# Performance work log

Hardware: AMD Instinct MI355X
Metric: run time of the kernel (lower is better)

The kernel has to match this reference:

```python
import math
import jax
import jax.numpy as jnp
from jax import lax
import numpy as np

D_MODEL = 2048
BATCH = 2
SEQ = 16384
DEPTH = 2

HEAD_DIM = 64
NSA_HEADS = 16
NSA_KV_HEADS = 2
NSA_HPG = NSA_HEADS // NSA_KV_HEADS
CMP_LEN = 32
CMP_STRIDE = 16
CMP_HIDDEN = 128
SLC_BLOCK = 64
N_SELECT = 16
NSA_WINDOW = 512
FORCE_BONUS = 1e4
SWA_HEADS = 16
SWA_KV_HEADS = 2
SWA_HPG = SWA_HEADS // SWA_KV_HEADS
SWA_WINDOW = 128
REL_BUCKETS = 32
REL_EXACT = 16
REL_MAX_DIST = 2048
PEER_HEADS = 8
PEER_NKEYS = 128
PEER_EXPERTS = PEER_NKEYS * PEER_NKEYS
PEER_QDIM = 256
PEER_TOPK = 16
PEER_CHUNK = 128

Q_BLOCK = 128
NEG = -1e30
RMS_EPS = 1e-6
NSA_Q_W = NSA_HEADS * HEAD_DIM
NSA_KV_W = NSA_KV_HEADS * HEAD_DIM
NSA_GATE_W = NSA_HEADS * 3
SWA_Q_W = SWA_HEADS * HEAD_DIM
SWA_KV_W = SWA_KV_HEADS * HEAD_DIM
MIX_WIDTH = NSA_Q_W + SWA_Q_W
PROJ_SPLITS = (NSA_Q_W, NSA_KV_W, NSA_KV_W, NSA_KV_W, NSA_KV_W, NSA_KV_W, NSA_KV_W, NSA_GATE_W, SWA_Q_W, SWA_KV_W, SWA_KV_W)
PROJ_WIDTH = sum(PROJ_SPLITS)
SLC_OFFSETS = (-1, 0, 1, 2, 3)
SLC_WEIGHTS = (1.0, 2.0, 2.0, 2.0, 1.0)


def rmsnorm(x, g):
    xf = x.astype(jnp.float32)
    y = xf * lax.rsqrt(jnp.mean(xf * xf, axis=-1, keepdims=True) + RMS_EPS)
    return (y * g.astype(jnp.float32)).astype(x.dtype)


def rel_bucket(dist):
    d = jnp.maximum(dist, 0)
    n_log = REL_BUCKETS - REL_EXACT
    large = REL_EXACT + (jnp.log(jnp.maximum(d, 1).astype(jnp.float32) / REL_EXACT)
                         / math.log(REL_MAX_DIST / REL_EXACT) * n_log).astype(jnp.int32)
    large = jnp.minimum(large, REL_BUCKETS - 1)
    return jnp.where(d < REL_EXACT, d, large)


def masked_softmax(logits, valid):
    p = jax.nn.softmax(jnp.where(valid, logits, NEG), axis=-1)
    return jnp.where(valid, p, 0.0)


def compress(k, pos, w1, w2):
    B, S, G, Dh = k.shape
    chunks = k.reshape(B, S // CMP_STRIDE, CMP_STRIDE, G, Dh)
    blocks = jnp.concatenate([chunks[:, :-1], chunks[:, 1:]], axis=2)
    blocks = blocks + pos[None, None, :, None, :]
    flat = jnp.moveaxis(blocks, 3, 2).reshape(B, blocks.shape[1], G, CMP_LEN * Dh)
    return jax.nn.gelu(flat @ w1) @ w2


def hybrid_mixer(xn, w_in, cmp_pos_k, cmp_w1_k, cmp_w2_k, cmp_pos_v, cmp_w1_v, cmp_w2_v,
                 sinks, rel_bias, w_out):
    B, S, _ = xn.shape
    f32 = jnp.float32
    GA, GB = NSA_KV_HEADS, SWA_KV_HEADS
    NS = S // SLC_BLOCK
    n_sel = min(N_SELECT, NS)
    scale = HEAD_DIM ** -0.5
    offs = [int(c) for c in np.cumsum(PROJ_SPLITS)[:-1]]
    (q_a, kc, vc, ks, vs, kw, vw, gate_a, q_b, k_b, v_b) = jnp.split(xn @ w_in, offs, axis=-1)

    q_a = q_a.reshape(B, S, GA, NSA_HPG, HEAD_DIM)
    q_b = q_b.reshape(B, S, GB, SWA_HPG, HEAD_DIM)
    gate_a = jax.nn.sigmoid(gate_a).reshape(B, S, GA, NSA_HPG, 3)
    kc_c = compress(kc.reshape(B, S, GA, HEAD_DIM), cmp_pos_k, cmp_w1_k, cmp_w2_k)
    vc_c = compress(vc.reshape(B, S, GA, HEAD_DIM), cmp_pos_v, cmp_w1_v, cmp_w2_v)
    n_cmp = kc_c.shape[1]
    cmp_end = jnp.arange(n_cmp) * CMP_STRIDE + CMP_LEN - 1
    ks_blk = ks.reshape(B, NS, SLC_BLOCK, GA, HEAD_DIM).transpose(0, 3, 1, 2, 4)
    vs_blk = vs.reshape(B, NS, SLC_BLOCK, GA, HEAD_DIM).transpose(0, 3, 1, 2, 4)
    pad_a = ((0, 0), (NSA_WINDOW, 0), (0, 0), (0, 0))
    kw_pad = jnp.pad(kw.reshape(B, S, GA, HEAD_DIM), pad_a)
    vw_pad = jnp.pad(vw.reshape(B, S, GA, HEAD_DIM), pad_a)
    pad_b = ((0, 0), (SWA_WINDOW, 0), (0, 0), (0, 0))
    kb_pad = jnp.pad(k_b.reshape(B, S, GB, HEAD_DIM), pad_b)
    vb_pad = jnp.pad(v_b.reshape(B, S, GB, HEAD_DIM), pad_b)

    bias_a = rel_bias[:, :NSA_HEADS].reshape(REL_BUCKETS, GA, NSA_HPG).astype(f32)
    bias_b = rel_bias[:, NSA_HEADS:].reshape(REL_BUCKETS, GB, SWA_HPG).astype(f32)
    sink = sinks.astype(f32).reshape(1, GB, SWA_HPG, 1, 1)
    b_idx = jnp.arange(B)[:, None, None, None]
    g_idx = jnp.arange(GA)[None, :, None, None]
    blk_ids = jnp.arange(NS)
    slc_tok = jnp.arange(SLC_BLOCK)

    def token_bias(table, dist):
        return table[rel_bucket(dist)].transpose(2, 3, 0, 1)

    def query_block(i):
        q0 = i * Q_BLOCK
        pos_q = q0 + jnp.arange(Q_BLOCK)
        qa = lax.dynamic_slice_in_dim(q_a, q0, Q_BLOCK, axis=1)
        dt = qa.dtype

        dist_c = pos_q[:, None] - cmp_end[None, :]
        lg_c = jnp.einsum('bqghd,bcgd->bghqc', qa, kc_c, preferred_element_type=f32) * scale
        p_cmp = masked_softmax(lg_c + token_bias(bias_a, dist_c), dist_c >= 0)
        o_cmp = jnp.einsum('bghqc,bcgd->bqghd', p_cmp.astype(dt), vc_c)

        imp = jnp.pad(p_cmp.sum(axis=2), ((0, 0), (0, 0), (0, 0), (1, 1)))
        imp_s = jnp.zeros(imp.shape[:-1] + (NS,), f32)
        for r, w in zip(SLC_OFFSETS, SLC_WEIGHTS):
            imp_s = imp_s + w * imp[..., r + 1: r + 2 + 4 * (NS - 1): 4]
        cb = pos_q[:, None] // SLC_BLOCK
        j = blk_ids[None, :]
        forced = (j == 0) | (j == cb) | (j == cb - 1)
        score = jnp.where(j > cb, NEG, imp_s + jnp.where(forced, FORCE_BONUS, 0.0))
        _, sel = lax.top_k(score, n_sel)
        ks_g = ks_blk[b_idx, g_idx, sel].reshape(B, GA, Q_BLOCK, n_sel * SLC_BLOCK, HEAD_DIM)
        vs_g = vs_blk[b_idx, g_idx, sel].reshape(B, GA, Q_BLOCK, n_sel * SLC_BLOCK, HEAD_DIM)
        kpos = (sel[..., None] * SLC_BLOCK + slc_tok).reshape(B, GA, Q_BLOCK, n_sel * SLC_BLOCK)
        dist_s = pos_q[:, None] - kpos
        bias_s = jnp.moveaxis(bias_a[rel_bucket(dist_s), g_idx], -1, 2)
        lg_s = jnp.einsum('bqghd,bgqkd->bghqk', qa, ks_g, preferred_element_type=f32) * scale
        p_s = masked_softmax(lg_s + bias_s, (dist_s >= 0)[:, :, None])
        o_slc = jnp.einsum('bghqk,bgqkd->bqghd', p_s.astype(dt), vs_g)

        La = Q_BLOCK + NSA_WINDOW
        kwin = lax.dynamic_slice_in_dim(kw_pad, q0, La, axis=1)
        vwin = lax.dynamic_slice_in_dim(vw_pad, q0, La, axis=1)
        kpos_w = q0 - NSA_WINDOW + jnp.arange(La)
        dist_w = pos_q[:, None] - kpos_w[None, :]
        valid_w = (dist_w >= 0) & (dist_w < NSA_WINDOW) & (kpos_w[None, :] >= 0)
        lg_w = jnp.einsum('bqghd,blgd->bghql', qa, kwin, preferred_element_type=f32) * scale
        p_w = masked_softmax(lg_w + token_bias(bias_a, dist_w), valid_w)
        o_win = jnp.einsum('bghql,blgd->bqghd', p_w.astype(dt), vwin)

        g = lax.dynamic_slice_in_dim(gate_a, q0, Q_BLOCK, axis=1)
        o_a = g[..., 0:1] * o_cmp + g[..., 1:2] * o_slc + g[..., 2:3] * o_win

        qb = lax.dynamic_slice_in_dim(q_b, q0, Q_BLOCK, axis=1)
        Lb = Q_BLOCK + SWA_WINDOW
        kbw = lax.dynamic_slice_in_dim(kb_pad, q0, Lb, axis=1)
        vbw = lax.dynamic_slice_in_dim(vb_pad, q0, Lb, axis=1)
        kpos_b = q0 - SWA_WINDOW + jnp.arange(Lb)
        dist_b = pos_q[:, None] - kpos_b[None, :]
        valid_b = (dist_b >= 0) & (dist_b < SWA_WINDOW) & (kpos_b[None, :] >= 0)
        lg_b = jnp.einsum('bqghd,blgd->bghql', qb, kbw, preferred_element_type=f32) * scale
        lg_b = jnp.where(valid_b, lg_b + token_bias(bias_b, dist_b), NEG)
        m = jnp.maximum(lg_b.max(axis=-1, keepdims=True), sink)
        e = jnp.exp(lg_b - m)
        p_b = e / (e.sum(axis=-1, keepdims=True) + jnp.exp(sink - m))
        o_b = jnp.einsum('bghql,blgd->bqghd', p_b.astype(dt), vbw)

        return jnp.concatenate([o_a.reshape(B, Q_BLOCK, NSA_Q_W),
                                o_b.reshape(B, Q_BLOCK, SWA_Q_W)], axis=-1)

    out = lax.map(query_block, jnp.arange(S // Q_BLOCK))
    out = out.transpose(1, 0, 2, 3).reshape(B, S, MIX_WIDTH)
    return out @ w_out


def peer(xn, wq, subkeys, u, v):
    B, S, D = xn.shape
    T = B * S
    xt = xn.reshape(T, D)
    q = (xt @ wq).reshape(T, PEER_HEADS, 2, PEER_QDIM // 2).astype(jnp.float32)
    s1 = jnp.einsum('thd,nd->thn', q[:, :, 0], subkeys[0].astype(jnp.float32))
    s2 = jnp.einsum('thd,nd->thn', q[:, :, 1], subkeys[1].astype(jnp.float32))
    v1, i1 = lax.top_k(s1, PEER_TOPK)
    v2, i2 = lax.top_k(s2, PEER_TOPK)
    cand = (v1[..., :, None] + v2[..., None, :]).reshape(T, PEER_HEADS, PEER_TOPK * PEER_TOPK)
    sc, ci = lax.top_k(cand, PEER_TOPK)
    e1 = jnp.take_along_axis(i1, ci // PEER_TOPK, axis=-1)
    e2 = jnp.take_along_axis(i2, ci % PEER_TOPK, axis=-1)
    idx = e1 * PEER_NKEYS + e2
    gate = jax.nn.softmax(sc, axis=-1).astype(xn.dtype)
    n_ch = T // PEER_CHUNK

    def chunk(args):
        xc, ic, gc = args
        h = jax.nn.gelu(jnp.einsum('cd,chkd->chk', xc, u[ic]))
        return jnp.einsum('chk,chkd->cd', gc * h, v[ic])

    out = lax.map(chunk, (xt.reshape(n_ch, PEER_CHUNK, D),
                          idx.reshape(n_ch, PEER_CHUNK, PEER_HEADS, PEER_TOPK),
                          gate.reshape(n_ch, PEER_CHUNK, PEER_HEADS, PEER_TOPK)))
    return out.reshape(B, S, D)


def setup_inputs(seed: int = 0) -> dict:
    key = jax.random.key(seed)
    ks = jax.random.split(key, 18)

    def nrm(k, shape, s):
        return jax.random.normal(k, shape, jnp.float32) * s

    return {
        'x': nrm(ks[0], (BATCH, SEQ, D_MODEL), 1.0),
        'attn_norm': 1.0 + nrm(ks[1], (DEPTH, D_MODEL), 0.02),
        'w_in': nrm(ks[2], (DEPTH, D_MODEL, PROJ_WIDTH), D_MODEL ** -0.5),
        'cmp_pos_k': nrm(ks[3], (DEPTH, CMP_LEN, HEAD_DIM), 0.1),
        'cmp_w1_k': nrm(ks[4], (DEPTH, CMP_LEN * HEAD_DIM, CMP_HIDDEN), (CMP_LEN * HEAD_DIM) ** -0.5),
        'cmp_w2_k': nrm(ks[5], (DEPTH, CMP_HIDDEN, HEAD_DIM), CMP_HIDDEN ** -0.5),
        'cmp_pos_v': nrm(ks[6], (DEPTH, CMP_LEN, HEAD_DIM), 0.1),
        'cmp_w1_v': nrm(ks[7], (DEPTH, CMP_LEN * HEAD_DIM, CMP_HIDDEN), (CMP_LEN * HEAD_DIM) ** -0.5),
        'cmp_w2_v': nrm(ks[8], (DEPTH, CMP_HIDDEN, HEAD_DIM), CMP_HIDDEN ** -0.5),
        'sinks': nrm(ks[9], (DEPTH, SWA_HEADS), 0.5),
        'w_out': nrm(ks[10], (DEPTH, MIX_WIDTH, D_MODEL), MIX_WIDTH ** -0.5),
        'ffn_norm': 1.0 + nrm(ks[11], (DEPTH, D_MODEL), 0.02),
        'peer_wq': nrm(ks[12], (DEPTH, D_MODEL, PEER_HEADS * PEER_QDIM), D_MODEL ** -0.5),
# ... rest of the reference not shown
```

## Files before the change

### kernel.hip

```cpp
#include <hip/hip_runtime.h>
#include <cstdio>
#include <cstdint>
__device__ __forceinline__ int opaque_tid() { int t = threadIdx.x; asm volatile("" : "+v"(t)); return t; }
namespace pg8 {
#define PG8_LAS __attribute__((address_space(3)))
typedef unsigned short bf16_t;
typedef short bf16x8 __attribute__((ext_vector_type(8)));
typedef float f32x4 __attribute__((ext_vector_type(4)));
typedef unsigned u32x4 __attribute__((ext_vector_type(4)));
constexpr int BM = 256, BK = 64, HALF = 128, HTB = HALF * BK * 2  , STAGE_BYTES = 8 * HTB, NXCD = 8, WGM = 8;

__host__ __device__ __forceinline__ int lds_byte(int r, int c) { const int st = (r >> 4) * 2 + (c >> 5), rr = r & 15, cc = c & 31, ob = rr * 64 + cc * 2; return st * 1024 + (ob ^ (((ob >> 9) & 1) << 5)); }
__host__ __device__ __forceinline__ void stage_rc(int b, int& R, int& C) { const int st = b / 1024, sb = b % 1024, swz = sb ^ (((sb >> 9) & 1) << 5); R = (st >> 1) * 16 + swz / 64; C = (st & 1) * 32 + (swz % 64) / 2; }
__host__ __device__ __forceinline__ int perm32(int rho) { const int n = rho >> 4, i = rho & 15; return 8 * (i >> 2) + 4 * n + (i & 3); }

struct Unit { int pm, pn; };
struct Gemm { const bf16_t* A; const bf16_t* Bt; int M, N, K; };

struct StaticOrder {
    int nM, nN, nwg, G, c;
    __host__ __device__ void init(int M, int N, int G_, int c_) { nM = M / BM; nN = N / BM; nwg = nM * nN; G = G_; c = c_; }
    __host__ __device__ bool next(int i, Unit& u) const {
        const long L = (long)i * G + c; if (L >= nwg) return false;
        int wgid = (int)L; { const int q = nwg / NXCD, r = nwg % NXCD, xcd = wgid % NXCD, off = wgid / NXCD; wgid = (xcd < r ? xcd * (q + 1) : r * (q + 1) + (xcd - r) * q) + off; }
// ... 852 lines not shown
                float lt = l + __shfl_xor(l, 16); lt += __shfl_xor(lt, 32); lt += __shfl_xor(lt, 8);
#pragma unroll
                for (int dt = 0; dt < 4; ++dt)
#pragma unroll
                    for (int r = 0; r < 4; ++r) o[dt][r] += __shfl_xor(o[dt][r], 8);
                const float gt1 = sigmoidf_(bf2f(Pb[(size_t)qp * NP + C_GATE + (g * 8 + hd) * 3 + 1]));
                const float inv = lt > 0.f ? gt1 / lt : 0.f;
                if (hh < 8) {
#pragma unroll
                    for (int dt = 0; dt < 4; ++dt)
#pragma unroll
                        for (int r = 0; r < 4; ++r) olds[(qi * 8 + hh) * 65 + 16 * dt + 4 * qd + r] += o[dt][r] * inv;
                }
            }
        }
        LDS_WAIT();
        {
            int lw = lane; asm volatile("" : "+v"(lw));
            const int c = lw & 31, hi = lw >> 5, h = c & 7, qpos = q0 + (c >> 3);
            const size_t mrow = (size_t)(b * S + qpos);
            const bf16_t* prow = P + mrow * NP;
            const float gt2 = sigmoidf_(bf2f(prow[C_GATE + (g * 8 + h) * 3 + 2]));
            bf16x8 qfw[4];
#pragma unroll
            for (int kk = 0; kk < 4; ++kk) qfw[kk] = *(const bf16x8*)(prow + C_QA + (g * 8 + h) * 64 + kk * 16 + hi * 8);
            float qnW; { float qn2 = sumsq8(qfw[0]) + sumsq8(qfw[1]) + sumsq8(qfw[2]) + sumsq8(qfw[3]); qn2 += __shfl_xor(qn2, 32); qnW = sqrtf(qn2); }
            float m = qnW * knW + bmaxA, l = 0.f;
            f32x16 o0, o1;
#pragma unroll
            for (int r = 0; r < 16; ++r) { o0[r] = 0.f; o1[r] = 0.f; }
            window_branch<512>(kwf, vwt, lw, qfw, lutW + h * LUTW_STRIDE + 32, q0, qpos, c, hi, m, l, o0, o1);
            const float lt = l + __shfl_xor(l, 32), inv = lt > 0.f ? gt2 / lt : 0.f;
            bf16_t* orow = O + mrow * D + (g * 8 + h) * 64;
#pragma unroll
            for (int dt = 0; dt < 2; ++dt)
#pragma unroll
                for (int q4 = 0; q4 < 4; ++q4) {
                    const f32x16& oo = dt ? o1 : o0;
                    const int d0 = dt * 32 + 8 * q4 + 4 * hi;
                    const float e0 = oo[4 * q4] * inv + olds[c * 65 + d0], e1 = oo[4 * q4 + 1] * inv + olds[c * 65 + d0 + 1];
                    const float e2 = oo[4 * q4 + 2] * inv + olds[c * 65 + d0 + 2], e3 = oo[4 * q4 + 3] * inv + olds[c * 65 + d0 + 3];
                    u32x2 w; w.x = pk2(e0, e1); w.y = pk2(e2, e3);
                    *(u32x2*)(orow + d0) = w;
                }
        }
        LDS_WAIT();
    }
}

DI unsigned ordf(float f) { const unsigned u = __builtin_bit_cast(unsigned, f); return (u & 0x80000000u) ? ~u : (u | 0x80000000u); }
DI float unordf(unsigned k) { const unsigned u = (k & 0x80000000u) ? (k & 0x7fffffffu) : ~k; return __builtin_bit_cast(float, u); }

DI void peer_half_topk(const bf16_t* qrow  , const bf16_t* subk  , int hi, int lane, LAS unsigned* ltop) {
    unsigned keys[64];
    asm volatile("" : "+v"(subk));
#pragma unroll
    for (int rt = 0; rt < 4; ++rt) {
        f32x16 acc;
#pragma unroll
        for (int r = 0; r < 16; ++r) acc[r] = 0.f;
#pragma unroll
        for (int kk = 0; kk < 8; ++kk) {
            const bf16x8 af = *(const bf16x8*)(subk + (size_t)(rt * 32) * 128 + kk * 16);
            const bf16x8 bf = *(const bf16x8*)(qrow + kk * 16);
            acc = MFMA32(af, bf, acc);
        }
#pragma unroll
        for (int r = 0; r < 16; ++r) { const int n = rt * 32 + crow(r, hi); keys[rt * 16 + r] = (ordf(acc[r]) & ~0x7Fu) | (unsigned)(127 - n); }
    }
#pragma unroll 1
    for (int k = 0; k < 16; ++k) {
        unsigned mx = keys[0];
#pragma unroll
        for (int i = 1; i < 64; ++i) mx = mx > keys[i] ? mx : keys[i];
        const unsigned om = (unsigned)__shfl_xor((int)mx, 32);
        mx = mx > om ? mx : om;
        ltop[k * 64 + lane] = mx;
#pragma unroll
        for (int i = 0; i < 64; ++i) keys[i] = keys[i] == mx ? 0u : keys[i];
    }
}

DI void phase_peer_select(const Args& a, int layer, LAS unsigned char* lds) {
    const int tid = opaque_tid(), lane = tid & 63, wave = tid >> 6;
    const int gw = blockIdx.x * 8 + wave, NGW = gridDim.x * 8;
    unsigned char* ws = a.ws;
    const bf16_t* Q2 = (const bf16_t*)(ws + WS_Q2);
    const bf16_t* subk = (const bf16_t*)(ws + WS_SUBK) + (size_t)layer * 2 * 128 * 128;
    int* IDX = (int*)(ws + WS_IDX);
    float* GATE = (float*)(ws + WS_GATE);
    LAS unsigned* lt1 = (LAS unsigned*)(lds + wave * 8192);
    LAS unsigned* lt2 = lt1 + 1024;
    const int c = lane & 31, hi = lane >> 5, tl = c >> 3, h = c & 7;
#pragma unroll 1
    for (int unit = gw; unit < M / 4; unit += NGW) {
        const size_t m = (size_t)unit * 4 + tl;
        const bf16_t* qrow = Q2 + m * D + h * 256 + hi * 8;
        peer_half_topk(qrow, subk + (size_t)c * 128 + hi * 8, hi, lane, lt1);
        peer_half_topk(qrow + 128, subk + 128 * 128 + (size_t)c * 128 + hi * 8, hi, lane, lt2);
        LDS_WAIT();
        unsigned t1[16], t2[16];
#pragma unroll
        for (int i = 0; i < 16; ++i) { t1[i] = lt1[i * 64 + lane]; t2[i] = lt2[i * 64 + lane]; }
        unsigned ck[16][16];
#pragma unroll
        for (int x = 0; x < 16; ++x)
#pragma unroll
            for (int y = 0; y < 16; ++y)
                if ((x + 1) * (y + 1) <= 16) ck[x][y] = (ordf(unordf(t1[x] & ~0x7Fu) + unordf(t2[y] & ~0x7Fu)) & ~0xFFu) | (unsigned)(255 - (x * 16 + y));
        const float scmax = unordf(ck[0][0] & ~0xFFu);
        int* ip = IDX + m * 128 + h * 16; float* gp = GATE + m * 128 + h * 16;
        float sum = 0.f;
#pragma unroll 1
        for (int k = 0; k < 16; ++k) {
            unsigned mx = 0u;
#pragma unroll
            for (int x = 0; x < 16; ++x)
#pragma unroll
                for (int y = 0; y < 16; ++y)
                    if ((x + 1) * (y + 1) <= 16) mx = mx > ck[x][y] ? mx : ck[x][y];
#pragma unroll
            for (int x = 0; x < 16; ++x)
#pragma unroll
                for (int y = 0; y < 16; ++y)
                    if ((x + 1) * (y + 1) <= 16) ck[x][y] = ck[x][y] == mx ? 0u : ck[x][y];
            const int ci = 255 - (int)(mx & 0xFFu);
            const int e = (int)(127u - (lt1[(ci >> 4) * 64 + lane] & 0x7Fu)) * 128 + (int)(127u - (lt2[(ci & 15) * 64 + lane] & 0x7Fu));
            const float ek = __expf(unordf(mx & ~0xFFu) - scmax);
            sum += ek;
            if (hi == 0) { ip[k] = e; gp[k] = ek; }
        }
        if (hi == 0) ((float*)(ws + WS_GSUM))[m * 8 + h] = 1.f / sum;
        LDS_WAIT();
    }
}

#define FP8_LO(w) __builtin_amdgcn_cvt_pk_f32_fp8((int)(w), false)
#define FP8_HI(w) __builtin_amdgcn_cvt_pk_f32_fp8((int)(w), true)
DI float dot16(const float (&x)[32], int o, const u32x4 w) {
    const f32x2 a0 = FP8_LO(w.x), a1 = FP8_HI(w.x), a2 = FP8_LO(w.y), a3 = FP8_HI(w.y), a4 = FP8_LO(w.z), a5 = FP8_HI(w.z), a6 = FP8_LO(w.w), a7 = FP8_HI(w.w);
    return (x[o + 0] * a0.x + x[o + 1] * a0.y + x[o + 2] * a1.x + x[o + 3] * a1.y) + (x[o + 4] * a2.x + x[o + 5] * a2.y + x[o + 6] * a3.x + x[o + 7] * a3.y)
         + (x[o + 8] * a4.x + x[o + 9] * a4.y + x[o + 10] * a5.x + x[o + 11] * a5.y) + (x[o + 12] * a6.x + x[o + 13] * a6.y + x[o + 14] * a7.x + x[o + 15] * a7.y);
}
DI float dot16p(const u32x4 xa, const u32x4 xb, const u32x4 w) {
    const f32x2 a0 = FP8_LO(w.x), a1 = FP8_HI(w.x), a2 = FP8_LO(w.y), a3 = FP8_HI(w.y), a4 = FP8_LO(w.z), a5 = FP8_HI(w.z), a6 = FP8_LO(w.w), a7 = FP8_HI(w.w);
    return (bflo(xa.x) * a0.x + bfhi(xa.x) * a0.y + bflo(xa.y) * a1.x + bfhi(xa.y) * a1.y) + (bflo(xa.z) * a2.x + bfhi(xa.z) * a2.y + bflo(xa.w) * a3.x + bfhi(xa.w) * a3.y)
         + (bflo(xb.x) * a4.x + bfhi(xb.x) * a4.y + bflo(xb.y) * a5.x + bfhi(xb.y) * a5.y) + (bflo(xb.z) * a6.x + bfhi(xb.z) * a6.y + bflo(xb.w) * a7.x + bfhi(xb.w) * a7.y);
}
DI void axpy16(float (&acc)[32], int o, float g, const u32x4 w) {
    const f32x2 a0 = FP8_LO(w.x), a1 = FP8_HI(w.x), a2 = FP8_LO(w.y), a3 = FP8_HI(w.y), a4 = FP8_LO(w.z), a5 = FP8_HI(w.z), a6 = FP8_LO(w.w), a7 = FP8_HI(w.w);
    acc[o + 0] += g * a0.x; acc[o + 1] += g * a0.y; acc[o + 2] += g * a1.x; acc[o + 3] += g * a1.y; acc[o + 4] += g * a2.x; acc[o + 5] += g * a2.y; acc[o + 6] += g * a3.x; acc[o + 7] += g * a3.y;
    acc[o + 8] += g * a4.x; acc[o + 9] += g * a4.y; acc[o + 10] += g * a5.x; acc[o + 11] += g * a5.y; acc[o + 12] += g * a6.x; acc[o + 13] += g * a6.y; acc[o + 14] += g * a7.x; acc[o + 15] += g * a7.y;
}
DI void phase_peer_gather(const Args& a, int layer) {
    const int tid = opaque_tid(), lane = tid & 63, wave = tid >> 6;
    const int gw = blockIdx.x * 8 + wave, NGW = gridDim.x * 8;
    unsigned char* ws = a.ws;
    const bf16_t* XN = (const bf16_t*)(ws + WS_XN);
    const unsigned char* U = ws + WS_U + (size_t)layer * NEXP * D;
    const unsigned char* V = ws + WS_V + (size_t)layer * NEXP * D;
    const unsigned lo16 = (unsigned)lane * 16u;
    const int* IDX = (const int*)(ws + WS_IDX);
    const float* GATE = (const float*)(ws + WS_GATE);
    const float* GSUM = (const float*)(ws + WS_GSUM);
#pragma unroll 1
    for (int m = gw; m < M; m += NGW) {
        u32x4 xp[4];
#pragma unroll
        for (int q = 0; q < 4; ++q) xp[q] = *(const u32x4*)(XN + (size_t)m * D + (q >> 1) * 1024 + lane * 16 + (q & 1) * 8);
        float acc[32];
#pragma unroll
        for (int i = 0; i < 32; ++i) acc[i] = 0.f;
        const int idA = IDX[(size_t)m * 128 + lane], idB = IDX[(size_t)m * 128 + 64 + lane];
        const float glA = GATE[(size_t)m * 128 + lane] * GSUM[(size_t)m * 8 + (lane >> 4)] * (1.f / V_SCALE);
        const float glB = GATE[(size_t)m * 128 + 64 + lane] * GSUM[(size_t)m * 8 + 4 + (lane >> 4)] * (1.f / V_SCALE);
        u32x4 cur[8];
#pragma unroll
        for (int j = 0; j < 4; ++j) { const unsigned of = (unsigned)__shfl(idA, j) * (unsigned)D + lo16; cur[2 * j] = *(const u32x4*)(U + of); cur[2 * j + 1] = *(const u32x4*)(U + of + 1024u); }
#pragma unroll 1
        for (int half = 0; half < 2; ++half) {
            const int idl = half ? idB : idA;
            const float gl = half ? glB : glA;
            float ghl = 0.f;
#pragma unroll 1
            for (int g4 = 0; g4 < 16; ++g4) {
                u32x4 nxt[8];
                { const unsigned char* base = g4 < 15 ? U : V; const int e0n = g4 < 15 ? (g4 + 1) * 4 : 0;
#pragma unroll
                  for (int j = 0; j < 4; ++j) { const unsigned of = (unsigned)__shfl(idl, e0n + j) * (unsigned)D + lo16; nxt[2 * j] = *(const u32x4*)(base + of); nxt[2 * j + 1] = *(const u32x4*)(base + of + 1024u); } }
                const float d0 = dot16p(xp[0], xp[1], cur[0]) + dot16p(xp[2], xp[3], cur[1]); __builtin_amdgcn_sched_barrier(0);
                const float d1 = dot16p(xp[0], xp[1], cur[2]) + dot16p(xp[2], xp[3], cur[3]); __builtin_amdgcn_sched_barrier(0);
                const float d2 = dot16p(xp[0], xp[1], cur[4]) + dot16p(xp[2], xp[3], cur[5]); __builtin_amdgcn_sched_barrier(0);
                const float d3 = dot16p(xp[0], xp[1], cur[6]) + dot16p(xp[2], xp[3], cur[7]); __builtin_amdgcn_sched_barrier(0);
                const bool p1 = lane & 1, p2 = lane & 2;
                const float b0 = (p1 ? d1 : d0) + __shfl_xor(p1 ? d0 : d1, 1);
                const float b1 = (p1 ? d3 : d2) + __shfl_xor(p1 ? d2 : d3, 1);
                float cs = (p2 ? b1 : b0) + __shfl_xor(p2 ? b0 : b1, 2);
                cs += __shfl_xor(cs, 4); cs += __shfl_xor(cs, 8); cs += __shfl_xor(cs, 16); cs += __shfl_xor(cs, 32);
                const float hv = gelu_tanh(cs * (1.f / U_SCALE));
                ghl = ((lane >> 2) == g4) ? hv * gl : ghl;
#pragma unroll
                for (int j = 0; j < 8; ++j) cur[j] = nxt[j];
            }
#pragma unroll 1
            for (int g4 = 0; g4 < 16; ++g4) {
                u32x4 nxt[8];
                { const unsigned char* base = g4 < 15 ? V : U; const int e0n = g4 < 15 ? (g4 + 1) * 4 : 0; const int ids = g4 < 15 ? idl : idB;
#pragma unroll
                  for (int j = 0; j < 4; ++j) { const unsigned of = (unsigned)__shfl(ids, e0n + j) * (unsigned)D + lo16; nxt[2 * j] = *(const u32x4*)(base + of); nxt[2 * j + 1] = *(const u32x4*)(base + of + 1024u); } }
#pragma unroll
                for (int j = 0; j < 4; ++j) { const float gv = __shfl(ghl, g4 * 4 + j); axpy16(acc, 0, gv, cur[2 * j]); axpy16(acc, 16, gv, cur[2 * j + 1]); __builtin_amdgcn_sched_barrier(0); }
#pragma unroll
                for (int j = 0; j < 8; ++j) cur[j] = nxt[j];
            }
        }
        float ss = 0.f;
#pragma unroll
        for (int q = 0; q < 4; ++q) {
            const f32x4* hp = (const f32x4*)(a.out + (size_t)m * D + (q >> 1) * 1024 + lane * 16 + (q & 1) * 8);
            const f32x4 h0 = hp[0], h1 = hp[1];
            acc[q * 8 + 0] += h0.x; acc[q * 8 + 1] += h0.y; acc[q * 8 + 2] += h0.z; acc[q * 8 + 3] += h0.w;
            acc[q * 8 + 4] += h1.x; acc[q * 8 + 5] += h1.y; acc[q * 8 + 6] += h1.z; acc[q * 8 + 7] += h1.w;
#pragma unroll
            for (int e = 0; e < 8; ++e) ss += acc[q * 8 + e] * acc[q * 8 + e];
            __builtin_amdgcn_sched_barrier(0);
        }
        const float rstd = rsqrtf(wave_sum(ss) * (1.f / D) + 1e-6f);
        const float* gn = layer + 1 < NLAYER ? a.attn_norm + (size_t)(layer + 1) * D : a.final_norm;
        asm volatile("" : "+s"(gn));
#pragma unroll
        for (int q = 0; q < 4; ++q) {
            const int col = (q >> 1) * 1024 + lane * 16 + (q & 1) * 8;
            const f32x4 g0 = *(const f32x4*)(gn + col), g1 = *(const f32x4*)(gn + col + 4);
            f32x4 h0, h1;
            h0.x = acc[q * 8 + 0]; h0.y = acc[q * 8 + 1]; h0.z = acc[q * 8 + 2]; h0.w = acc[q * 8 + 3];
            h1.x = acc[q * 8 + 4]; h1.y = acc[q * 8 + 5]; h1.z = acc[q * 8 + 6]; h1.w = acc[q * 8 + 7];
            const f32x4 y0 = h0 * rstd * g0, y1 = h1 * rstd * g1;
            f32x4* hp = (f32x4*)(a.out + (size_t)m * D + col);
            if (layer + 1 < NLAYER) {
                hp[0] = h0; hp[1] = h1;
                u32x4 w; w.x = pk2(y0.x, y0.y); w.y = pk2(y0.z, y0.w); w.z = pk2(y1.x, y1.y); w.w = pk2(y1.z, y1.w);
                *(u32x4*)((bf16_t*)(ws + WS_XN) + (size_t)m * D + col) = w;
            } else { hp[0] = y0; hp[1] = y1; }
            __builtin_amdgcn_sched_barrier(0);
        }
    }
}

constexpr size_t WS_BAR = 95 * MiB;
#define XB_TMO      128
#define XB_XCNT(j)  (256  + 64 * (j))
#define XB_XSUB(j)  (1280 + 64 * (j))
#define XB_XGEN(j)  (2304 + 64 * (j))
#define XB_TOP      3328
#define XB_TOPGEN   3392
#define XCD_BAR_WORDS 3456
#define XB_SPIN_CAP (1u << 18)

__device__ __forceinline__ unsigned xb_ld(unsigned* p)              { return __hip_atomic_load(p, __ATOMIC_RELAXED, __HIP_MEMORY_SCOPE_AGENT); }
__device__ __forceinline__ unsigned xb_add(unsigned* p, unsigned v) { return __hip_atomic_fetch_add(p, v, __ATOMIC_RELAXED, __HIP_MEMORY_SCOPE_AGENT); }
__device__ __forceinline__ unsigned xb_xcc_id() { return (unsigned)__builtin_amdgcn_s_getreg((3 << 11) | 20) & 0xFu; }
#define XB_SPIN(cond, bar) do { unsigned _sp = 0; while (cond) { __builtin_amdgcn_s_sleep(1); \
    if ((++_sp & 255u) == 0u) { if (xb_ld(&(bar)[XB_TMO])) break; if (_sp > XB_SPIN_CAP) { atomicAdd(&(bar)[XB_TMO], 1u); break; } } } } while (0)

struct XcdBarrier {
    unsigned* bar; unsigned x;
    volatile LAS unsigned* st;
};

__device__ __forceinline__ XcdBarrier xcd_barrier_post(unsigned* bar, volatile LAS unsigned* st) {
    XcdBarrier b; b.bar = bar; b.x = xb_xcc_id(); b.st = st;
    if (threadIdx.x == 0) (void)xb_add(&bar[XB_XCNT(b.x)], 1u);
    return b;
}
__device__ __forceinline__ void xcd_barrier_complete(unsigned* bar, unsigned x, unsigned& nloc, unsigned& nx) {
    const unsigned G = gridDim.x * gridDim.y * gridDim.z;
    unsigned sum, cnt, mine, sp = 0u;
    for (;;) {
        sum = 0u; cnt = 0u; mine = 0u;
#pragma unroll
        for (unsigned j = 0; j < 16; ++j) { const unsigned c = xb_ld(&bar[XB_XCNT(j)]); sum += c; cnt += (c > 0u) ? 1u : 0u; mine = (j == x) ? c : mine; }
        if (sum == G) break;
        __builtin_amdgcn_s_sleep(1);
        if ((++sp & 255u) == 0u) { if (xb_ld(&bar[XB_TMO])) break; if (sp > XB_SPIN_CAP) { atomicAdd(&bar[XB_TMO], 1u); break; } }
    }
    nloc = mine > 0u ? mine : 1u; nx = cnt > 0u ? cnt : 1u;
}

__device__ __forceinline__ void xcd_barrier(const XcdBarrier& b) {
    asm volatile("s_waitcnt vmcnt(0)" ::: "memory");
    __syncthreads();
    if (threadIdx.x == 0) {
        unsigned* bar = b.bar;
        __builtin_amdgcn_s_waitcnt(0);
        unsigned nloc = b.st[0], nx = b.st[1];
        if (nloc == 0u) { xcd_barrier_complete(bar, b.x, nloc, nx); b.st[0] = nloc; b.st[1] = nx; }
        const unsigned old = xb_add(&bar[XB_XSUB(b.x)], 1u);
        const unsigned gen = old / nloc;
        if (old + 1u == (gen + 1u) * nloc) {
            __builtin_amdgcn_fence(__ATOMIC_RELEASE, "agent");
            asm volatile("s_waitcnt vmcnt(0)" ::: "memory");
            const unsigned og = xb_add(&bar[XB_TOP], 1u);
            const unsigned tg = og / nx;
            if (og + 1u == (tg + 1u) * nx) xb_add(&bar[XB_TOPGEN], 1u);
            else XB_SPIN(xb_ld(&bar[XB_TOPGEN]) == tg, bar);
            __builtin_amdgcn_fence(__ATOMIC_ACQUIRE, "agent");
            xb_add(&bar[XB_XGEN(b.x)], 1u);
            asm volatile("s_waitcnt vmcnt(0)" ::: "memory");
        } else {
            XB_SPIN(xb_ld(&bar[XB_XGEN(b.x)]) == gen, bar);
            __builtin_amdgcn_fence(__ATOMIC_ACQUIRE, "agent");
            asm volatile("s_waitcnt vmcnt(0)" ::: "memory");
        }
    }
    __syncthreads();
}

constexpr int NPHASE = 20;
template <int KIND>
DI void run_phase(const Args& a, int layer, LAS unsigned char* lds) {
    unsigned char* ws = a.ws;
    if constexpr (KIND == 0) { phase_prologue(a, lds); phase_rms_bf16(a.x, a.attn_norm, (bf16_t*)(ws + WS_XN)); }
    if constexpr (KIND == 1) phase_rms_bf16(layer == 0 ? a.x : a.out, a.attn_norm + (size_t)layer * D, (bf16_t*)(ws + WS_XN));
    if constexpr (KIND == 2 || KIND == 7) {
        const bool inproj = KIND == 2;
        const int N = inproj ? C_GATE : D, ldw = inproj ? NP : D;
        pg8::Gemm g{(const bf16_t*)(ws + WS_XN), (const bf16_t*)(ws + (inproj ? WS_WIN : WS_WQ)) + (size_t)layer * ldw * D, M, N, D};
        pg8::StaticOrder So; So.init(M, N, (int)gridDim.x, (int)blockIdx.x);
        pg8::EpiBf16<0> E{(bf16_t*)(ws + (inproj ? WS_P : WS_Q2)), ldw, nullptr, 0, 0, 1.f};
        pg8::gemm_phase<pg8::EpiBf16<0>, pg8::StaticOrder, true, true>(lds, g, So, E);
    }
    if constexpr (KIND == 3) phase_prep(a, layer, lds);
    if constexpr (KIND == 4) phase_attn(a, layer, lds);
    if constexpr (KIND == 5) {
        pg8::Gemm g{(const bf16_t*)(ws + WS_O), (const bf16_t*)(ws + WS_WOUT) + (size_t)layer * D * D, M, D, D};
        pg8::StaticOrder So; So.init(M, D, (int)gridDim.x, (int)blockIdx.x);
        EpiResid E{layer == 0 ? a.x : a.out, a.out, D};
        pg8::gemm_phase<EpiResid, pg8::StaticOrder, true, true>(lds, g, So, E);
    }
    if constexpr (KIND == 6) phase_rms_bf16(a.out, a.ffn_norm + (size_t)layer * D, (bf16_t*)(ws + WS_XN));
    if constexpr (KIND == 8) phase_peer_select(a, layer, lds);
    if constexpr (KIND == 9) phase_peer_gather(a, layer);
    if constexpr (KIND == 10) phase_rms_final(a.out, a.final_norm);
}

#ifndef MK_PER_PHASE
#define MK_PER_PHASE 0
#endif

#if MK_PER_PHASE
template <int KIND>
__global__ void __launch_bounds__(NTHREADS, 2) k_phase(Args a, int layer) {
    extern __shared__ __attribute__((aligned(16))) unsigned char lds_raw[];
    run_phase<KIND>(a, layer, (LAS unsigned char*)lds_raw);
}
template <int KIND> static void launch_phase(const Args& a, int layer, int grid, hipStream_t stream) {
    static bool attr = false;
    if (!attr) { (void)hipFuncSetAttribute((const void*)k_phase<KIND>, hipFuncAttributeMaxDynamicSharedMemorySize, LDS_BYTES); attr = true; }
    hipLaunchKernelGGL(k_phase<KIND>, dim3(grid), dim3(NTHREADS), LDS_BYTES, stream, a, layer);
}
#else
__global__ void __launch_bounds__(NTHREADS, 2) hybrid_fwd(Args a) {
    extern __shared__ __attribute__((aligned(16))) unsigned char lds_raw[];
    LAS unsigned char* lds = (LAS unsigned char*)lds_raw;
    volatile LAS unsigned* bst = (volatile LAS unsigned*)(lds + LDS_BYTES - 16);
    if (threadIdx.x < 4) bst[threadIdx.x] = 0u;
    __syncthreads();
    const XcdBarrier xbar = xcd_barrier_post((unsigned*)(a.ws + WS_BAR), bst);
    bool first_seam = true;
#pragma unroll 1
    for (int ph = a.ph_lo; ph < a.ph_hi; ++ph) {
        if (ph == NPHASE - 1 || ph == 10 || ph == 1) continue;
        if (ph == 0) run_phase<0>(a, 0, lds);
        else if (ph == NPHASE - 1) run_phase<10>(a, 0, lds);
        else {
            const int layer = (ph - 1) / 9, k = (ph - 1) % 9;
            if (k == 0) run_phase<1>(a, layer, lds);
            else if (k == 1) run_phase<2>(a, layer, lds);
            else if (k == 2) run_phase<3>(a, layer, lds);
            else if (k == 3) run_phase<4>(a, layer, lds);
            else if (k == 4) run_phase<5>(a, layer, lds);
            else if (k == 5) run_phase<6>(a, layer, lds);
            else if (k == 6) run_phase<7>(a, layer, lds);
            else if (k == 7) run_phase<8>(a, layer, lds);
            else run_phase<9>(a, layer, lds);
        }
        if (ph + 1 < a.ph_hi) { if (first_seam) { cg::this_grid().sync(); first_seam = false; } else xcd_barrier(xbar); }
    }
}
#endif

extern "C" void kernel_launch(void* const* d_in, const int* in_sizes, int n_in, void* d_out, int out_size, void* d_ws, size_t ws_size, hipStream_t stream) {
    static int grid = 0;
    if (grid == 0) {
        if (n_in != 18 || out_size != M * D || ws_size < WS_END) { fprintf(stderr, "kernel_launch: unexpected shapes (n_in %d, out %d, ws %zu)\n", n_in, out_size, ws_size); grid = -1; return; }
        int dev = 0, cus = 0;
        if (hipGetDevice(&dev) != hipSuccess || hipDeviceGetAttribute(&cus, hipDeviceAttributeMultiprocessorCount, dev) != hipSuccess) { grid = -1; return; }
#if !MK_PER_PHASE
        if (hipFuncSetAttribute((const void*)hybrid_fwd, hipFuncAttributeMaxDynamicSharedMemorySize, LDS_BYTES) != hipSuccess) { fprintf(stderr, "kernel_launch: hipFuncSetAttribute failed\n"); grid = -1; return; }
        int per_cu = 0;
        if (hipOccupancyMaxActiveBlocksPerMultiprocessor(&per_cu, (const void*)hybrid_fwd, NTHREADS, LDS_BYTES) != hipSuccess || per_cu < 1) fprintf(stderr, "kernel_launch: occupancy query says %d\n", per_cu);
        (void)hipGetLastError();
#endif
        grid = cus;
    }
    if (grid < 0) return;
    Args a{};
    a.x = (const float*)d_in[0]; a.attn_norm = (const float*)d_in[1]; a.w_in = (const float*)d_in[2]; a.cmp_pos_k = (const float*)d_in[3];
    a.cmp_w1_k = (const float*)d_in[4]; a.cmp_w2_k = (const float*)d_in[5]; a.cmp_pos_v = (const float*)d_in[6]; a.cmp_w1_v = (const float*)d_in[7];
    a.cmp_w2_v = (const float*)d_in[8]; a.sinks = (const float*)d_in[9]; a.w_out = (const float*)d_in[10]; a.ffn_norm = (const float*)d_in[11];
    a.peer_wq = (const float*)d_in[12]; a.peer_subkeys = (const float*)d_in[13]; a.peer_u = (const float*)d_in[14]; a.peer_v = (const float*)d_in[15];
    a.rel_bias = (const float*)d_in[16]; a.final_norm = (const float*)d_in[17];
    a.out = (float*)d_out; a.ws = (unsigned char*)d_ws;
    a.ph_lo = 0; a.ph_hi = NPHASE;
#if MK_PER_PHASE
    launch_phase<0>(a, 0, grid, stream);
    for (int l = 0; l < NLAYER; ++l) {
        launch_phase<2>(a, l, grid, stream); launch_phase<3>(a, l, grid, stream);
        launch_phase<4>(a, l, grid, stream); launch_phase<5>(a, l, grid, stream); launch_phase<6>(a, l, grid, stream);
        launch_phase<7>(a, l, grid, stream); launch_phase<8>(a, l, grid, stream); launch_phase<9>(a, l, grid, stream);
    }
#else
    (void)hipMemsetAsync((unsigned char*)d_ws + WS_BAR, 0, 16384, stream);
    void* args[] = {&a};
    const hipError_t e = hipLaunchCooperativeKernel((const void*)hybrid_fwd, dim3(grid), dim3(NTHREADS), args, LDS_BYTES, stream);
    if (e != hipSuccess) fprintf(stderr, "kernel_launch: cooperative launch failed: %s (grid %d)\n", hipGetErrorString(e), grid);
#endif
}
```

Before: 10.21 ms.

## Split PEER gather into separate U-dot and V-accumulate phases with cross-row prefetch

The fused PEER gather phase becomes two grid-wide phases. The first computes gelu(x·U) for all 128 selected experts and writes the gated hidden values back into the GATE buffer. The second accumulates the V rows, adds the residual and applies the next RMSNorm. Each phase prefetches the next row's indices, activations and first expert loads, so the software pipeline runs across rows instead of draining at every row. The cost is an extra grid barrier per layer and a round trip through workspace memory for the hidden values.

New measurement: 9.994 ms. 2.1% less time.

```diff
diff --git a/kernel.hip b/kernel.hip
--- a/kernel.hip
+++ b/kernel.hip
@@ -1028,97 +1028,131 @@
     acc[o + 0] += g * a0.x; acc[o + 1] += g * a0.y; acc[o + 2] += g * a1.x; acc[o + 3] += g * a1.y; acc[o + 4] += g * a2.x; acc[o + 5] += g * a2.y; acc[o + 6] += g * a3.x; acc[o + 7] += g * a3.y;
     acc[o + 8] += g * a4.x; acc[o + 9] += g * a4.y; acc[o + 10] += g * a5.x; acc[o + 11] += g * a5.y; acc[o + 12] += g * a6.x; acc[o + 13] += g * a6.y; acc[o + 14] += g * a7.x; acc[o + 15] += g * a7.y;
 }
-DI void phase_peer_gather(const Args& a, int layer) {
+DI void gat_load8(const unsigned char* base, int idlo, int idhi, int g4, unsigned lo16, u32x4 (&buf)[8]) {
+    const int ids = g4 < 16 ? idlo : idhi, e0 = (g4 & 15) * 4;
+#pragma unroll
+    for (int j = 0; j < 4; ++j) { const unsigned of = (unsigned)__shfl(ids, e0 + j) * (unsigned)D + lo16; buf[2 * j] = *(const u32x4*)(base + of); buf[2 * j + 1] = *(const u32x4*)(base + of + 1024u); }
+}
+DI float dots4(const u32x4 (&xp)[4], const u32x4 b0, const u32x4 b1, const u32x4 b2, const u32x4 b3, const u32x4 b4, const u32x4 b5, const u32x4 b6, const u32x4 b7, int lane) {
+    const float d0 = dot16p(xp[0], xp[1], b0) + dot16p(xp[2], xp[3], b1); __builtin_amdgcn_sched_barrier(0);
+    const float d1 = dot16p(xp[0], xp[1], b2) + dot16p(xp[2], xp[3], b3); __builtin_amdgcn_sched_barrier(0);
+    const float d2 = dot16p(xp[0], xp[1], b4) + dot16p(xp[2], xp[3], b5); __builtin_amdgcn_sched_barrier(0);
+    const float d3 = dot16p(xp[0], xp[1], b6) + dot16p(xp[2], xp[3], b7); __builtin_amdgcn_sched_barrier(0);
+    const bool p1 = lane & 1, p2 = lane & 2;
+    const float b0s = (p1 ? d1 : d0) + __shfl_xor(p1 ? d0 : d1, 1);
+    const float b1s = (p1 ? d3 : d2) + __shfl_xor(p1 ? d2 : d3, 1);
+    float cs = (p2 ? b1s : b0s) + __shfl_xor(p2 ? b0s : b1s, 2);
+    cs += __shfl_xor(cs, 4); cs += __shfl_xor(cs, 8); cs += __shfl_xor(cs, 16); cs += __shfl_xor(cs, 32);
+    return cs;
+}
+DI void phase_peer_u(const Args& a, int layer) {
     const int tid = opaque_tid(), lane = tid & 63, wave = tid >> 6;
     const int gw = blockIdx.x * 8 + wave, NGW = gridDim.x * 8;
     unsigned char* ws = a.ws;
     const bf16_t* XN = (const bf16_t*)(ws + WS_XN);
     const unsigned char* U = ws + WS_U + (size_t)layer * NEXP * D;
+    const unsigned lo16 = (unsigned)lane * 16u;
+    const int* IDX = (const int*)(ws + WS_IDX);
+    float* GATE = (float*)(ws + WS_GATE);
+    const float* GSUM = (const float*)(ws + WS_GSUM);
+    int m = gw;
+    if (m < M) {
+        int idA = IDX[(size_t)m * 128 + lane], idB = IDX[(size_t)m * 128 + 64 + lane];
+        u32x4 xp[4];
+#pragma unroll
+        for (int q = 0; q < 4; ++q) xp[q] = *(const u32x4*)(XN + (size_t)m * D + (q >> 1) * 1024 + lane * 16 + (q & 1) * 8);
+        u32x4 cur[8];
+        gat_load8(U, idA, idB, 0, lo16, cur);
+#pragma unroll 1
+        for (; m < M; m += NGW) {
+            const int mn = m + NGW < M ? m + NGW : m;
+            const int idAn = IDX[(size_t)mn * 128 + lane], idBn = IDX[(size_t)mn * 128 + 64 + lane];
+            u32x4 xpn[4];
+#pragma unroll
+            for (int q = 0; q < 4; ++q) xpn[q] = *(const u32x4*)(XN + (size_t)mn * D + (q >> 1) * 1024 + lane * 16 + (q & 1) * 8);
+            const float glA = GATE[(size_t)m * 128 + lane] * GSUM[(size_t)m * 8 + (lane >> 4)] * (1.f / V_SCALE);
+            const float glB = GATE[(size_t)m * 128 + 64 + lane] * GSUM[(size_t)m * 8 + 4 + (lane >> 4)] * (1.f / V_SCALE);
+            float ghA = 0.f, ghB = 0.f;
+#pragma unroll 1
+            for (int g4 = 0; g4 < 32; ++g4) {
+                u32x4 nxt[8];
+                if (g4 < 31) gat_load8(U, idA, idB, g4 + 1, lo16, nxt); else gat_load8(U, idAn, idBn, 0, lo16, nxt);
+                const float c0 = dots4(xp, cur[0], cur[1], cur[2], cur[3], cur[4], cur[5], cur[6], cur[7], lane);
+                const float hv = gelu_tanh(c0 * (1.f / U_SCALE));
+                const bool mine = (lane >> 2) == (g4 & 15);
+                if (g4 < 16) ghA = mine ? hv * glA : ghA; else ghB = mine ? hv * glB : ghB;
+#pragma unroll
+                for (int j = 0; j < 8; ++j) cur[j] = nxt[j];
+            }
+            GATE[(size_t)m * 128 + lane] = ghA; GATE[(size_t)m * 128 + 64 + lane] = ghB;
+            idA = idAn; idB = idBn;
+#pragma unroll
+            for (int q = 0; q < 4; ++q) xp[q] = xpn[q];
+        }
+    }
+}
+DI void phase_peer_v(const Args& a, int layer) {
+    const int tid = opaque_tid(), lane = tid & 63, wave = tid >> 6;
+    const int gw = blockIdx.x * 8 + wave, NGW = gridDim.x * 8;
+    unsigned char* ws = a.ws;
     const unsigned char* V = ws + WS_V + (size_t)layer * NEXP * D;
     const unsigned lo16 = (unsigned)lane * 16u;
     const int* IDX = (const int*)(ws + WS_IDX);
-    const float* GATE = (const float*)(ws + WS_GATE);
-    const float* GSUM = (const float*)(ws + WS_GSUM);
-#pragma unroll 1
-    for (int m = gw; m < M; m += NGW) {
-        u32x4 xp[4];
-#pragma unroll
-        for (int q = 0; q < 4; ++q) xp[q] = *(const u32x4*)(XN + (size_t)m * D + (q >> 1) * 1024 + lane * 16 + (q & 1) * 8);
-        float acc[32];
-#pragma unroll
-        for (int i = 0; i < 32; ++i) acc[i] = 0.f;
-        const int idA = IDX[(size_t)m * 128 + lane], idB = IDX[(size_t)m * 128 + 64 + lane];
-        const float glA = GATE[(size_t)m * 128 + lane] * GSUM[(size_t)m * 8 + (lane >> 4)] * (1.f / V_SCALE);
-        const float glB = GATE[(size_t)m * 128 + 64 + lane] * GSUM[(size_t)m * 8 + 4 + (lane >> 4)] * (1.f / V_SCALE);
+    const float* GH = (const float*)(ws + WS_GATE);
+    int m = gw;
+    if (m < M) {
+        int idA = IDX[(size_t)m * 128 + lane], idB = IDX[(size_t)m * 128 + 64 + lane];
         u32x4 cur[8];
-#pragma unroll
-        for (int j = 0; j < 4; ++j) { const unsigned of = (unsigned)__shfl(idA, j) * (unsigned)D + lo16; cur[2 * j] = *(const u32x4*)(U + of); cur[2 * j + 1] = *(const u32x4*)(U + of + 1024u); }
-#pragma unroll 1
-        for (int half = 0; half < 2; ++half) {
-            const int idl = half ? idB : idA;
-            const float gl = half ? glB : glA;
-            float ghl = 0.f;
-#pragma unroll 1
-            for (int g4 = 0; g4 < 16; ++g4) {
+        gat_load8(V, idA, idB, 0, lo16, cur);
+#pragma unroll 1
+        for (; m < M; m += NGW) {
+            const int mn = m + NGW < M ? m + NGW : m;
+            const int idAn = IDX[(size_t)mn * 128 + lane], idBn = IDX[(size_t)mn * 128 + 64 + lane];
+            const float ghA = GH[(size_t)m * 128 + lane], ghB = GH[(size_t)m * 128 + 64 + lane];
+            float acc[32];
+#pragma unroll
+            for (int i = 0; i < 32; ++i) acc[i] = 0.f;
+#pragma unroll 1
+            for (int g4 = 0; g4 < 32; ++g4) {
                 u32x4 nxt[8];
-                { const unsigned char* base = g4 < 15 ? U : V; const int e0n = g4 < 15 ? (g4 + 1) * 4 : 0;
-#pragma unroll
-                  for (int j = 0; j < 4; ++j) { const unsigned of = (unsigned)__shfl(idl, e0n + j) * (unsigned)D + lo16; nxt[2 * j] = *(const u32x4*)(base + of); nxt[2 * j + 1] = *(const u32x4*)(base + of + 1024u); } }
-                const float d0 = dot16p(xp[0], xp[1], cur[0]) + dot16p(xp[2], xp[3], cur[1]); __builtin_amdgcn_sched_barrier(0);
-                const float d1 = dot16p(xp[0], xp[1], cur[2]) + dot16p(xp[2], xp[3], cur[3]); __builtin_amdgcn_sched_barrier(0);
-                const float d2 = dot16p(xp[0], xp[1], cur[4]) + dot16p(xp[2], xp[3], cur[5]); __builtin_amdgcn_sched_barrier(0);
-                const float d3 = dot16p(xp[0], xp[1], cur[6]) + dot16p(xp[2], xp[3], cur[7]); __builtin_amdgcn_sched_barrier(0);
-                const bool p1 = lane & 1, p2 = lane & 2;
-                const float b0 = (p1 ? d1 : d0) + __shfl_xor(p1 ? d0 : d1, 1);
-                const float b1 = (p1 ? d3 : d2) + __shfl_xor(p1 ? d2 : d3, 1);
-                float cs = (p2 ? b1 : b0) + __shfl_xor(p2 ? b0 : b1, 2);
-                cs += __shfl_xor(cs, 4); cs += __shfl_xor(cs, 8); cs += __shfl_xor(cs, 16); cs += __shfl_xor(cs, 32);
-                const float hv = gelu_tanh(cs * (1.f / U_SCALE));
-                ghl = ((lane >> 2) == g4) ? hv * gl : ghl;
+                if (g4 < 31) gat_load8(V, idA, idB, g4 + 1, lo16, nxt); else gat_load8(V, idAn, idBn, 0, lo16, nxt);
+                const float ghs = g4 < 16 ? ghA : ghB;
+#pragma unroll
+                for (int j = 0; j < 4; ++j) { const float gv = __shfl(ghs, (g4 & 15) * 4 + j); axpy16(acc, 0, gv, cur[2 * j]); axpy16(acc, 16, gv, cur[2 * j + 1]); __builtin_amdgcn_sched_barrier(0); }
 #pragma unroll
                 for (int j = 0; j < 8; ++j) cur[j] = nxt[j];
             }
-#pragma unroll 1
-            for (int g4 = 0; g4 < 16; ++g4) {
-                u32x4 nxt[8];
-                { const unsigned char* base = g4 < 15 ? V : U; const int e0n = g4 < 15 ? (g4 + 1) * 4 : 0; const int ids = g4 < 15 ? idl : idB;
-#pragma unroll
-                  for (int j = 0; j < 4; ++j) { const unsigned of = (unsigned)__shfl(ids, e0n + j) * (unsigned)D + lo16; nxt[2 * j] = *(const u32x4*)(base + of); nxt[2 * j + 1] = *(const u32x4*)(base + of + 1024u); } }
-#pragma unroll
-                for (int j = 0; j < 4; ++j) { const float gv = __shfl(ghl, g4 * 4 + j); axpy16(acc, 0, gv, cur[2 * j]); axpy16(acc, 16, gv, cur[2 * j + 1]); __builtin_amdgcn_sched_barrier(0); }
-#pragma unroll
-                for (int j = 0; j < 8; ++j) cur[j] = nxt[j];
-            }
-        }
-        float ss = 0.f;
-#pragma unroll
-        for (int q = 0; q < 4; ++q) {
-            const f32x4* hp = (const f32x4*)(a.out + (size_t)m * D + (q >> 1) * 1024 + lane * 16 + (q & 1) * 8);
-            const f32x4 h0 = hp[0], h1 = hp[1];
-            acc[q * 8 + 0] += h0.x; acc[q * 8 + 1] += h0.y; acc[q * 8 + 2] += h0.z; acc[q * 8 + 3] += h0.w;
-            acc[q * 8 + 4] += h1.x; acc[q * 8 + 5] += h1.y; acc[q * 8 + 6] += h1.z; acc[q * 8 + 7] += h1.w;
-#pragma unroll
-            for (int e = 0; e < 8; ++e) ss += acc[q * 8 + e] * acc[q * 8 + e];
-            __builtin_amdgcn_sched_barrier(0);
-        }
-        const float rstd = rsqrtf(wave_sum(ss) * (1.f / D) + 1e-6f);
-        const float* gn = layer + 1 < NLAYER ? a.attn_norm + (size_t)(layer + 1) * D : a.final_norm;
-        asm volatile("" : "+s"(gn));
-#pragma unroll
-        for (int q = 0; q < 4; ++q) {
-            const int col = (q >> 1) * 1024 + lane * 16 + (q & 1) * 8;
-            const f32x4 g0 = *(const f32x4*)(gn + col), g1 = *(const f32x4*)(gn + col + 4);
-            f32x4 h0, h1;
-            h0.x = acc[q * 8 + 0]; h0.y = acc[q * 8 + 1]; h0.z = acc[q * 8 + 2]; h0.w = acc[q * 8 + 3];
-            h1.x = acc[q * 8 + 4]; h1.y = acc[q * 8 + 5]; h1.z = acc[q * 8 + 6]; h1.w = acc[q * 8 + 7];
-            const f32x4 y0 = h0 * rstd * g0, y1 = h1 * rstd * g1;
-            f32x4* hp = (f32x4*)(a.out + (size_t)m * D + col);
-            if (layer + 1 < NLAYER) {
-                hp[0] = h0; hp[1] = h1;
-                u32x4 w; w.x = pk2(y0.x, y0.y); w.y = pk2(y0.z, y0.w); w.z = pk2(y1.x, y1.y); w.w = pk2(y1.z, y1.w);
-                *(u32x4*)((bf16_t*)(ws + WS_XN) + (size_t)m * D + col) = w;
-            } else { hp[0] = y0; hp[1] = y1; }
-            __builtin_amdgcn_sched_barrier(0);
+            idA = idAn; idB = idBn;
+            float ss = 0.f;
+#pragma unroll
+            for (int q = 0; q < 4; ++q) {
+                const f32x4* hp = (const f32x4*)(a.out + (size_t)m * D + (q >> 1) * 1024 + lane * 16 + (q & 1) * 8);
+                const f32x4 h0 = hp[0], h1 = hp[1];
+                acc[q * 8 + 0] += h0.x; acc[q * 8 + 1] += h0.y; acc[q * 8 + 2] += h0.z; acc[q * 8 + 3] += h0.w;
+                acc[q * 8 + 4] += h1.x; acc[q * 8 + 5] += h1.y; acc[q * 8 + 6] += h1.z; acc[q * 8 + 7] += h1.w;
+#pragma unroll
+                for (int e = 0; e < 8; ++e) ss += acc[q * 8 + e] * acc[q * 8 + e];
+                __builtin_amdgcn_sched_barrier(0);
+            }
+            const float rstd = rsqrtf(wave_sum(ss) * (1.f / D) + 1e-6f);
+            const float* gn = layer + 1 < NLAYER ? a.attn_norm + (size_t)(layer + 1) * D : a.final_norm;
+            asm volatile("" : "+s"(gn));
+#pragma unroll
+            for (int q = 0; q < 4; ++q) {
+                const int col = (q >> 1) * 1024 + lane * 16 + (q & 1) * 8;
+                const f32x4 g0 = *(const f32x4*)(gn + col), g1 = *(const f32x4*)(gn + col + 4);
+                f32x4 h0, h1;
+                h0.x = acc[q * 8 + 0]; h0.y = acc[q * 8 + 1]; h0.z = acc[q * 8 + 2]; h0.w = acc[q * 8 + 3];
+                h1.x = acc[q * 8 + 4]; h1.y = acc[q * 8 + 5]; h1.z = acc[q * 8 + 6]; h1.w = acc[q * 8 + 7];
+                const f32x4 y0 = h0 * rstd * g0, y1 = h1 * rstd * g1;
+                f32x4* hp = (f32x4*)(a.out + (size_t)m * D + col);
+                if (layer + 1 < NLAYER) {
+                    hp[0] = h0; hp[1] = h1;
+                    u32x4 w; w.x = pk2(y0.x, y0.y); w.y = pk2(y0.z, y0.w); w.z = pk2(y1.x, y1.y); w.w = pk2(y1.z, y1.w);
+                    *(u32x4*)((bf16_t*)(ws + WS_XN) + (size_t)m * D + col) = w;
+                } else { hp[0] = y0; hp[1] = y1; }
+                __builtin_amdgcn_sched_barrier(0);
+            }
         }
     }
 }
@@ -1192,7 +1226,7 @@
     __syncthreads();
 }
 
-constexpr int NPHASE = 20;
+constexpr int NPHASE = 22, PH_PER_LAYER = 10;
 template <int KIND>
 DI void run_phase(const Args& a, int layer, LAS unsigned char* lds) {
     unsigned char* ws = a.ws;
@@ -1216,7 +1250,8 @@
     }
     if constexpr (KIND == 6) phase_rms_bf16(a.out, a.ffn_norm + (size_t)layer * D, (bf16_t*)(ws + WS_XN));
     if constexpr (KIND == 8) phase_peer_select(a, layer, lds);
-    if constexpr (KIND == 9) phase_peer_gather(a, layer);
+    if constexpr (KIND == 9) phase_peer_u(a, layer);
+    if constexpr (KIND == 14) phase_peer_v(a, layer);
     if constexpr (KIND == 10) phase_rms_final(a.out, a.final_norm);
 }
 
@@ -1246,11 +1281,11 @@
     bool first_seam = true;
 #pragma unroll 1
     for (int ph = a.ph_lo; ph < a.ph_hi; ++ph) {
-        if (ph == NPHASE - 1 || ph == 10 || ph == 1) continue;
+        if (ph == NPHASE - 1 || ph == 1 + PH_PER_LAYER || ph == 1) continue;
         if (ph == 0) run_phase<0>(a, 0, lds);
         else if (ph == NPHASE - 1) run_phase<10>(a, 0, lds);
         else {
-            const int layer = (ph - 1) / 9, k = (ph - 1) % 9;
+            const int layer = (ph - 1) / PH_PER_LAYER, k = (ph - 1) % PH_PER_LAYER;
             if (k == 0) run_phase<1>(a, layer, lds);
             else if (k == 1) run_phase<2>(a, layer, lds);
             else if (k == 2) run_phase<3>(a, layer, lds);
@@ -1259,7 +1294,8 @@
             else if (k == 5) run_phase<6>(a, layer, lds);
             else if (k == 6) run_phase<7>(a, layer, lds);
             else if (k == 7) run_phase<8>(a, layer, lds);
-            else run_phase<9>(a, layer, lds);
+            else if (k == 8) run_phase<9>(a, layer, lds);
+            else run_phase<14>(a, layer, lds);
         }
         if (ph + 1 < a.ph_hi) { if (first_seam) { cg::this_grid().sync(); first_seam = false; } else xcd_barrier(xbar); }
     }
@@ -1294,7 +1330,7 @@
     for (int l = 0; l < NLAYER; ++l) {
         launch_phase<2>(a, l, grid, stream); launch_phase<3>(a, l, grid, stream);
         launch_phase<4>(a, l, grid, stream); launch_phase<5>(a, l, grid, stream); launch_phase<6>(a, l, grid, stream);
-        launch_phase<7>(a, l, grid, stream); launch_phase<8>(a, l, grid, stream); launch_phase<9>(a, l, grid, stream);
+        launch_phase<7>(a, l, grid, stream); launch_phase<8>(a, l, grid, stream); launch_phase<9>(a, l, grid, stream); launch_phase<14>(a, l, grid, stream);
     }
 #else
     (void)hipMemsetAsync((unsigned char*)d_ws + WS_BAR, 0, 16384, stream);
```
